# Performance work log

Measured on AMD Instinct MI355X. Metric: run time of the kernel, lower is better.

Reference implementation:

```python
import math
import jax, jax.numpy as jnp
from jax import lax
import numpy as np

D_MODEL = 1024
BATCH = 8
SEQ = 8192
DEPTH = 2

PLE_DIM = 256
D_FF = 2816
DA_QK_DIM = 64
DA_V_DIM = 2 * DA_QK_DIM
DA_HEADS = (D_MODEL // 2) // DA_V_DIM
DA_WIDTH = DA_HEADS * DA_V_DIM
SSM_GROUP = 16
SSM_WIDTH = D_MODEL // 4
SSM_GROUPS = SSM_WIDTH // SSM_GROUP
SSM_STATE = 64
SA_HEAD_DIM = 64
SA_WIDTH = D_MODEL // 4
SA_HEADS = SA_WIDTH // SA_HEAD_DIM
IDX_HEADS = 8
IDX_DIM = 32
TOPK_MAX = 256
REL_BUCKETS = 32
REL_MAX_DIST = 128
N_ATT_HEADS = DA_HEADS + SA_HEADS
Q_BLOCK = 128
D_MIX = DA_WIDTH + SSM_WIDTH + SA_WIDTH
ALPHA = (2 * DEPTH) ** 0.25
BETA = (8 * DEPTH) ** -0.25
LN_EPS = 1e-5
IN_SIZES = (DA_HEADS * 2 * DA_QK_DIM, DA_HEADS * 2 * DA_QK_DIM, DA_HEADS * DA_V_DIM,
            SSM_WIDTH,
            SA_HEADS * SA_HEAD_DIM, SA_HEAD_DIM, SA_HEAD_DIM,
            IDX_HEADS * IDX_DIM, IDX_DIM, IDX_HEADS)
IN_COLS = sum(IN_SIZES)


def layer_norm(x, g, b):
    xf = x.astype(jnp.float32)
    mu = xf.mean(-1, keepdims=True)
    var = jnp.square(xf - mu).mean(-1, keepdims=True)
    return ((xf - mu) * lax.rsqrt(var + LN_EPS) * g + b).astype(x.dtype)


def rms_norm(x, g):
    xf = x.astype(jnp.float32)
    return (xf * lax.rsqrt(jnp.mean(xf * xf, -1, keepdims=True) + LN_EPS) * g).astype(x.dtype)


def swiglu(x, w_gate, w_up, w_down):
    return (jax.nn.silu(x @ w_gate) * (x @ w_up)) @ w_down


def t5_bucket(rel):
    n = jnp.maximum(rel, 0)
    max_exact = REL_BUCKETS // 2
    nf = jnp.maximum(n, 1).astype(jnp.float32)
    large = max_exact + (jnp.log(nf / max_exact) / math.log(REL_MAX_DIST / max_exact)
                         * (REL_BUCKETS - max_exact)).astype(jnp.int32)
    large = jnp.minimum(large, REL_BUCKETS - 1)
    return jnp.where(n < max_exact, n, large)


def diff_attention(q, k, v, lam, bias_table):
    bsz, L, H = q.shape[0], q.shape[1], q.shape[2]
    nb = L // Q_BLOCK
    scale = DA_QK_DIM ** -0.5
    key_pos = jnp.arange(L)
    q_blocks = q.reshape(bsz, nb, Q_BLOCK, H, 2, DA_QK_DIM).swapaxes(0, 1)

    def block(args):
        qb, start = args
        qpos = start + jnp.arange(Q_BLOCK)
        rel = qpos[:, None] - key_pos[None, :]
        bias = bias_table[t5_bucket(rel)].transpose(2, 0, 1).astype(jnp.float32)
        s = jnp.einsum('bqhcd,bshcd->bhcqs', qb, k).astype(jnp.float32) * scale + bias[None, :, None]
        s = jnp.where(rel >= 0, s, -jnp.inf)
        pr = jax.nn.softmax(s, axis=-1)
        a = (pr[:, :, 0] - lam * pr[:, :, 1]).astype(v.dtype)
        return jnp.einsum('bhqs,bshe->bqhe', a, v)

    o = lax.map(block, (q_blocks, jnp.arange(nb) * Q_BLOCK))
    return o.swapaxes(0, 1).reshape(bsz, L, H, DA_V_DIM)


def _ssm_combine(e1, e2):
    a1r, a1i, b1r, b1i = e1
    a2r, a2i, b2r, b2i = e2
    return (a2r * a1r - a2i * a1i, a2r * a1i + a2i * a1r,
            a2r * b1r - a2i * b1i + b2r, a2r * b1i + a2i * b1r + b2i)


def s5_ssm(u, lam_re, lam_im, log_dt, b_re, b_im, c_re, c_im, d_skip, w_glu):
    f32 = jnp.float32
    bsz, L, _ = u.shape
    ug = u.reshape(bsz, L, SSM_GROUPS, SSM_GROUP).astype(f32)
    dt = jnp.exp(log_dt.astype(f32))[:, None]
    lr, li = lam_re.astype(f32), lam_im.astype(f32)
    mag = jnp.exp(lr * dt)
    ab_re, ab_im = mag * jnp.cos(li * dt), mag * jnp.sin(li * dt)
    den = lr * lr + li * li
    nr, ni = ab_re - 1.0, ab_im
    f_re, f_im = (nr * lr + ni * li) / den, (ni * lr - nr * li) / den
    br, bi = b_re.astype(f32), b_im.astype(f32)
    bb_re = f_re[..., None] * br - f_im[..., None] * bi
    bb_im = f_re[..., None] * bi + f_im[..., None] * br
    bu_re = jnp.einsum('gpc,blgc->blgp', bb_re, ug)
    bu_im = jnp.einsum('gpc,blgc->blgp', bb_im, ug)
    a_re = jnp.broadcast_to(ab_re, bu_re.shape)
    a_im = jnp.broadcast_to(ab_im, bu_re.shape)
    _, _, x_re, x_im = lax.associative_scan(_ssm_combine, (a_re, a_im, bu_re, bu_im), axis=1)
    y = (jnp.einsum('gcp,blgp->blgc', c_re.astype(f32), x_re)
         - jnp.einsum('gcp,blgp->blgc', c_im.astype(f32), x_im))
    y = y + d_skip.astype(f32).reshape(SSM_GROUPS, SSM_GROUP) * ug
    y = jax.nn.gelu(y.reshape(bsz, L, SSM_WIDTH))
    y = y * jax.nn.sigmoid(y @ w_glu.astype(f32))
    return y.astype(u.dtype)


def dsa_attention(q, k, v, qi, ki, wi, bias_table):
    bsz, L = q.shape[0], q.shape[1]
    topk = min(TOPK_MAX, L // 4)
    nb = L // Q_BLOCK
    key_pos = jnp.arange(L)
    scale = SA_HEAD_DIM ** -0.5
    w_scale = IDX_HEADS ** -0.5 * IDX_DIM ** -0.5

    def to_blocks(a):
        return a.reshape(bsz, nb, Q_BLOCK, *a.shape[2:]).swapaxes(0, 1)

    def block(args):
        qb, qib, wib, start = args
        qpos = start + jnp.arange(Q_BLOCK)
        iscore = jax.nn.relu(jnp.einsum('bqhd,bsd->bqhs', qib, ki).astype(jnp.float32))
        iscore = jnp.einsum('bqhs,bqh->bqs', iscore, wib.astype(jnp.float32) * w_scale)
        iscore = jnp.where(key_pos[None, :] <= qpos[:, None], iscore, -jnp.inf)
        _, idx = lax.top_k(iscore, topk)
        k_sel = jax.vmap(lambda kk, ii: kk[ii])(k, idx)
        v_sel = jax.vmap(lambda vv, ii: vv[ii])(v, idx)
        rel = qpos[None, :, None] - idx
        bias = bias_table[t5_bucket(rel)].transpose(0, 3, 1, 2).astype(jnp.float32)
        s = jnp.einsum('bqhd,bqkd->bhqk', qb, k_sel).astype(jnp.float32) * scale + bias
        s = jnp.where((rel >= 0)[:, None], s, -jnp.inf)
        pr = jax.nn.softmax(s, axis=-1).astype(v.dtype)
        return jnp.einsum('bhqk,bqkd->bqhd', pr, v_sel)

    o = lax.map(block, (to_blocks(q), to_blocks(qi), to_blocks(wi), jnp.arange(nb) * Q_BLOCK))
    return o.swapaxes(0, 1).reshape(bsz, L, SA_WIDTH)


def hybrid_mixer(x, w_in, w_o, lam_q1, lam_k1, lam_q2, lam_k2, lam_init, subln_g,
                 ssm_lam_re, ssm_lam_im, ssm_log_dt, ssm_b_re, ssm_b_im, ssm_c_re, ssm_c_im,
                 ssm_d, ssm_w_glu, rel_bias):
    bsz, L, _ = x.shape
    h = x @ w_in
    offsets = [int(o) for o in np.cumsum(IN_SIZES)[:-1]]
    da_q, da_k, da_v, ssm_u, sa_q, sa_k, sa_v, ix_q, ix_k, ix_w = jnp.split(h, offsets, axis=-1)
    lam = (jnp.exp(jnp.sum(lam_q1.astype(jnp.float32) * lam_k1))
           - jnp.exp(jnp.sum(lam_q2.astype(jnp.float32) * lam_k2)) + lam_init)
    o_da = diff_attention(da_q.reshape(bsz, L, DA_HEADS, 2, DA_QK_DIM),
                          da_k.reshape(bsz, L, DA_HEADS, 2, DA_QK_DIM),
                          da_v.reshape(bsz, L, DA_HEADS, DA_V_DIM),
                          lam, rel_bias[:, :DA_HEADS])
    o_da = (rms_norm(o_da, subln_g) * (1.0 - lam_init)).reshape(bsz, L, DA_WIDTH)
    o_ssm = s5_ssm(ssm_u, ssm_lam_re, ssm_lam_im, ssm_log_dt, ssm_b_re, ssm_b_im,
                   ssm_c_re, ssm_c_im, ssm_d, ssm_w_glu)
    o_sa = dsa_attention(sa_q.reshape(bsz, L, SA_HEADS, SA_HEAD_DIM), sa_k, sa_v,
                         ix_q.reshape(bsz, L, IDX_HEADS, IDX_DIM), ix_k, ix_w,
                         rel_bias[:, DA_HEADS:])
    return jnp.concatenate([o_da, o_ssm, o_sa], axis=-1) @ w_o


def setup_inputs(seed: int = 0) -> dict:
    key = jax.random.key(seed)
    ks = iter(jax.random.split(key, 40))
    f32 = jnp.float32

    def nrm(shape, scale):
        return jax.random.normal(next(ks), shape, f32) * scale

    def gain(shape):
        return 1.0 + nrm(shape, 0.02)

    N = DEPTH
    n_idx = jnp.arange(SSM_STATE, dtype=f32)
    log_dt = jax.random.uniform(next(ks), (N, SSM_GROUPS), f32, math.log(1e-3), math.log(1e-1))
    return {
        'x': nrm((BATCH, SEQ, D_MODEL), 1.0),
        'p': nrm((DEPTH, BATCH, SEQ, PLE_DIM), 1.0),
        'rel_bias': nrm((REL_BUCKETS, N_ATT_HEADS), 0.5),
        'ffn1_w_gate': nrm((N, D_MODEL, D_FF), D_MODEL ** -0.5),
        'ffn1_w_up': nrm((N, D_MODEL, D_FF), D_MODEL ** -0.5),
        'ffn1_w_down': nrm((N, D_FF, D_MODEL), D_FF ** -0.5 * BETA),
        'ln1_g': gain((N, D_MODEL)),
        'ln1_b': nrm((N, D_MODEL), 0.02),
        'w_in': nrm((N, D_MODEL, IN_COLS), D_MODEL ** -0.5),
        'w_o': nrm((N, D_MIX, D_MODEL), D_MIX ** -0.5 * BETA),
        'da_lam_q1': nrm((N, DA_QK_DIM), 0.1),
        'da_lam_k1': nrm((N, DA_QK_DIM), 0.1),
        'da_lam_q2': nrm((N, DA_QK_DIM), 0.1),
        'da_lam_k2': nrm((N, DA_QK_DIM), 0.1),
        'da_subln_g': gain((N, DA_V_DIM)),
        'ssm_lam_re': -0.5 + nrm((N, SSM_GROUPS, SSM_STATE), 0.01),
        'ssm_lam_im': jnp.pi * n_idx + nrm((N, SSM_GROUPS, SSM_STATE), 0.01),
        'ssm_log_dt': log_dt,
        'ssm_b_re': nrm((N, SSM_GROUPS, SSM_STATE, SSM_GROUP), (2.0 * SSM_GROUP) ** -0.5),
        'ssm_b_im': nrm((N, SSM_GROUPS, SSM_STATE, SSM_GROUP), (2.0 * SSM_GROUP) ** -0.5),
        'ssm_c_re': nrm((N, SSM_GROUPS, SSM_GROUP, SSM_STATE), SSM_STATE ** -0.5),
        'ssm_c_im': nrm((N, SSM_GROUPS, SSM_GROUP, SSM_STATE), SSM_STATE ** -0.5),
        'ssm_d': nrm((N, SSM_WIDTH), 1.0),
        'ssm_w_glu': nrm((N, SSM_WIDTH, SSM_WIDTH), SSM_WIDTH ** -0.5),
        'ln2_g': gain((N, D_MODEL)),
        'ln2_b': nrm((N, D_MODEL), 0.02),
# ... rest of the reference not shown
```

## Files before the change

### kernel.hip

```cpp
#include <hip/hip_runtime.h>
#include <hip/hip_cooperative_groups.h>
#include <stdint.h>
#include <math.h>
#include <stdio.h>
#include <string.h>
namespace cg = cooperative_groups;

#ifndef MULTI_LAUNCH
#define MULTI_LAUNCH 0
#endif

typedef unsigned short u16;
typedef __attribute__((ext_vector_type(8))) short bf16x8;
typedef __attribute__((ext_vector_type(4))) short s16x4;
typedef __attribute__((ext_vector_type(16))) float f32x16;
typedef __attribute__((ext_vector_type(4))) unsigned u32x4;
typedef __attribute__((ext_vector_type(2))) unsigned u32x2;

#define DI __device__ __forceinline__
#define MFMA32(a, b, c) __builtin_amdgcn_mfma_f32_32x32x16_bf16((a), (b), (c), 0, 0, 0)

constexpr int T_ = 65536;
constexpr int L_ = 8192;
constexpr int D_ = 1024;
// ... 81 lines not shown
DI void gemm_main(f32x16 (&acc)[2][2], GemmPre& R, const u16* __restrict__ A, int lda, const u16* __restrict__ B, int ldb, int K, u16* sm) {
  const int tid = tidx(), lane = tid & 63, wave = tid >> 6;
  const int wm = wave >> 1, wn = wave & 1, r = lane & 31, hh = lane >> 5;
  const int srow = tid >> 3, sk = (tid & 7) * 8;
  const u16* Ap = A + (size_t)srow * lda + sk;
  const u16* Bp = B + (size_t)srow * ldb + sk;
#define G_STORE(RA, RB, BUF) { u16* d_ = sm + (BUF) * 2 * GT_; _Pragma("unroll") for (int i = 0; i < 4; i++) { *(u32x4*)(d_ + (srow + i * 32) * GS_ + sk) = RA[i]; *(u32x4*)(d_ + GT_ + (srow + i * 32) * GS_ + sk) = RB[i]; } }
#define G_COMPUTE(BUF) { const u16* sA = sm + (BUF) * 2 * GT_; const u16* sB = sA + GT_; \
    _Pragma("unroll") for (int ks = 0; ks < 4; ks++) { \
      const bf16x8 fa0 = *(const bf16x8*)(sA + (wm * 64 + r) * GS_ + ks * 16 + hh * 8); \
      const bf16x8 fa1 = *(const bf16x8*)(sA + (wm * 64 + 32 + r) * GS_ + ks * 16 + hh * 8); \
      const bf16x8 fb0 = *(const bf16x8*)(sB + (wn * 64 + r) * GS_ + ks * 16 + hh * 8); \
      const bf16x8 fb1 = *(const bf16x8*)(sB + (wn * 64 + 32 + r) * GS_ + ks * 16 + hh * 8); \
      acc[0][0] = MFMA32(fa0, fb0, acc[0][0]); acc[0][1] = MFMA32(fa0, fb1, acc[0][1]); \
      acc[1][0] = MFMA32(fa1, fb0, acc[1][0]); acc[1][1] = MFMA32(fa1, fb1, acc[1][1]); } }
  const int nk = K >> 6;
  __syncthreads();
  G_STORE(R.a0, R.b0, 0)
  G_LOAD(R.a0, R.b0, 2)
  __syncthreads();
  int kt = 0;
#pragma unroll 1
  for (; kt + 4 < nk; kt += 2) {
    G_COMPUTE(0)
    G_STORE(R.a1, R.b1, 1)
    __syncthreads();
    G_LOAD(R.a1, R.b1, kt + 3)
    G_COMPUTE(1)
    G_STORE(R.a0, R.b0, 0)
    __syncthreads();
    G_LOAD(R.a0, R.b0, kt + 4)
  }
  G_COMPUTE(0)
  G_STORE(R.a1, R.b1, 1)
  __syncthreads();
  G_LOAD(R.a1, R.b1, kt + 3)
  G_COMPUTE(1)
  G_STORE(R.a0, R.b0, 0)
  __syncthreads();
  G_COMPUTE(0)
  G_STORE(R.a1, R.b1, 1)
  __syncthreads();
  G_COMPUTE(1)
#undef G_STORE
#undef G_COMPUTE
}
#undef G_LOAD

DI bool tile_at(int it, int bid, int nb, int TM, int TN, int& tm, int& tn) {
  if ((nb & 7) == 0 && (TM & 63) == 0) {
    const int xcd = bid & 7, lw = bid >> 3, nlw = nb >> 3;
    const int lt = lw + it * nlw, per = (TM >> 3) * TN;
    if (lt >= per) return false;
    const int g = lt / (8 * TN), rem = lt - g * 8 * TN;
    tn = rem >> 3; tm = xcd * (TM >> 3) + g * 8 + (rem & 7);
    return true;
  } else {
    const int t = bid + it * nb;
    if (t >= TM * TN) return false;
    tn = t / TM; tm = t - tn * TM;
    return true;
  }
}

template <class AF, class BF, class EPI>
DI void gemm_phase(int TM, int TN, int K, int lda, int ldb, AF a_of, BF b_of, EPI epi, int bid, int nb, u16* sm) {
  GemmPre R;
  int tm, tn;
  bool have = tile_at(0, bid, nb, TM, TN, tm, tn);
  if (have) gemm_prefetch(R, a_of(tm), lda, b_of(tn), ldb);
  for (int it = 0; have; it++) {
    f32x16 acc[2][2] = {{zero16(), zero16()}, {zero16(), zero16()}};
    gemm_main(acc, R, a_of(tm), lda, b_of(tn), ldb, K, sm);
    int tm2 = 0, tn2 = 0;
    const bool have2 = tile_at(it + 1, bid, nb, TM, TN, tm2, tn2);
    if (have2) gemm_prefetch(R, a_of(tm2), lda, b_of(tn2), ldb);
    epi(acc, tm, tn);
    have = have2; tm = tm2; tn = tn2;
  }
}

DI void transpose_job(const float* __restrict__ src, int K, int N, u16* __restrict__ dst, int mode, int bid, int nb, float* tile) {
  const int tid = tidx();
  const int tk = K >> 6, tn = (N + 63) >> 6;
  for (int t = bid; t < tk * tn; t += nb) {
    const int k0 = (t % tk) * 64, n0 = (t / tk) * 64;
    __syncthreads();
#pragma unroll 4
    for (int i = 0; i < 16; i++) {
      const int k = i * 4 + (tid >> 6), n = tid & 63;
      tile[k * 65 + n] = (n0 + n < N) ? src[(size_t)(k0 + k) * N + n0 + n] : 0.f;
    }
    __syncthreads();
#pragma unroll 4
    for (int i = 0; i < 16; i++) {
      const int n = i * 4 + (tid >> 6), k = tid & 63;
      const int ng = n0 + n;
      if (ng < N) {
        int row = ng;
        if (mode == 1) row = (ng >> 5) * 64 + (ng & 31);
        else if (mode == 2) row = (ng >> 5) * 64 + 32 + (ng & 31);
        dst[(size_t)row * K + k0 + k] = f2bf(tile[k * 65 + n]);
      }
    }
  }
}

DI void phase_prep(const Params& P, int bid, int nb, char* smem) {
// ... 160 lines not shown
DI void phase_w_in(const u16* __restrict__ Xb, const u16* __restrict__ Win, char* mb, int bid, int nb, u16* sm) {
  const int lane = tidx() & 63, wave = tidx() >> 6, wm = wave >> 1, wn = wave & 1, r = lane & 31, hh = lane >> 5;
  u16* Qd = (u16*)(mb + M_QD); u16* Kd = (u16*)(mb + M_KD); u16* Vt = (u16*)(mb + M_VT); float* U = (float*)(mb + M_U);
  u16* Qs = (u16*)(mb + M_QS); u16* Qi = (u16*)(mb + M_QI); u16* Ks = (u16*)(mb + M_KS); u16* Vs = (u16*)(mb + M_VS);
  u16* Ki = (u16*)(mb + M_KI); float* Wi = (float*)(mb + M_WI);
  gemm_phase(512, 20, 1024, 1024, 1024,
    [&](int tm) { return Xb + (size_t)tm * 128 * 1024; }, [&](int tn) { return Win + (size_t)tn * 128 * 1024; },
    [&](f32x16 (&acc)[2][2], int tm, int tn) {
#pragma unroll
    for (int ni = 0; ni < 2; ni++) {
      const int c0 = tn * 128 + wn * 64 + ni * 32;
      const int c = c0 + r;
#pragma unroll
      for (int mi = 0; mi < 2; mi++) {
        const int rowb = tm * 128 + wm * 64 + mi * 32;
        if (c0 >= 1024 && c0 < 1536) {
          const int cc = c - 1024, head = cc >> 7, dv = cc & 127;
          const int b = rowb >> 13, t0 = rowb & 8191;
#pragma unroll
          for (int g4 = 0; g4 < 4; g4++) {
            uint2 v = make_uint2(pack2(acc[mi][ni][4 * g4], acc[mi][ni][4 * g4 + 1]), pack2(acc[mi][ni][4 * g4 + 2], acc[mi][ni][4 * g4 + 3]));
            const int tt = t0 + 8 * g4 + 4 * hh;
            *(uint2*)(Vt + ((size_t)(((b * 4 + head) * 128 + (tt >> 6)) * 128 + dv)) * 64 + (tt & 63)) = v;
          }
        } else {
#pragma unroll
          for (int i = 0; i < 16; i++) {
            const size_t row = rowb + crow(i, hh);
            const float v = acc[mi][ni][i];
            if (c0 < 512) Qd[row * 512 + c] = f2bf(v);
            else if (c0 < 1024) {
              const int cc = c - 512;
              Kd[((size_t)((((int)(row >> 13) * 4 + (cc >> 7)) * 2 + ((cc >> 6) & 1))) * L_ + (row & 8191)) * 64 + (cc & 63)] = f2bf(v);
            }
            else if (c0 < 1792) U[row * 256 + (c - 1536)] = v;
            else if (c0 < 2048) Qs[row * 256 + (c - 1792)] = f2bf(v);
            else if (c0 < 2112) Ks[row * 64 + (c - 2048)] = f2bf(v);
            else if (c0 < 2176) Vs[row * 64 + (c - 2112)] = f2bf(v);
            else if (c0 < 2432) Qi[row * 256 + (c - 2176)] = f2bf(v);
            else if (c0 < 2464) Ki[row * 32 + (c - 2432)] = f2bf(v);
            else if (c0 == 2464) { if (r < 8) Wi[row * 8 + r] = v * 0.0625f; }
          }
        }
      }
    }
  }, bid, nb, sm);
}

DI void phase_ln(float* x, u16* __restrict__ xb, const float* __restrict__ g, const float* __restrict__ bta, int bid, int nb) {
  const int lane = tidx() & 63, wave = tidx() >> 6;
  float4 gg[4], bb[4];
#pragma unroll
  for (int i = 0; i < 4; i++) { gg[i] = *(const float4*)(g + i * 256 + lane * 4); bb[i] = *(const float4*)(bta + i * 256 + lane * 4); }
  for (int row = bid * 4 + wave; row < T_; row += nb * 4) {
    float4 v[4];
#pragma unroll
    for (int i = 0; i < 4; i++) v[i] = *(const float4*)(x + (size_t)row * 1024 + i * 256 + lane * 4);
    float s = 0.f;
#pragma unroll
    for (int i = 0; i < 4; i++) s += v[i].x + v[i].y + v[i].z + v[i].w;
    const float mu = wave_sum(s) * (1.f / 1024.f);
    float q = 0.f;
#pragma unroll
    for (int i = 0; i < 4; i++) { v[i].x -= mu; v[i].y -= mu; v[i].z -= mu; v[i].w -= mu; q += v[i].x * v[i].x + v[i].y * v[i].y + v[i].z * v[i].z + v[i].w * v[i].w; }
    const float rs = rsqrtf(wave_sum(q) * (1.f / 1024.f) + LN_EPS_);
#pragma unroll
    for (int i = 0; i < 4; i++) {
      float4 o;
      o.x = v[i].x * rs * gg[i].x + bb[i].x; o.y = v[i].y * rs * gg[i].y + bb[i].y;
      o.z = v[i].z * rs * gg[i].z + bb[i].z; o.w = v[i].w * rs * gg[i].w + bb[i].w;
      *(float4*)(x + (size_t)row * 1024 + i * 256 + lane * 4) = o;
      *(uint2*)(xb + (size_t)row * 1024 + i * 256 + lane * 4) = make_uint2(pack2(o.x, o.y), pack2(o.z, o.w));
    }
  }
}

DI float gelu_tanh(float x) { const float u = 0.7978845608028654f * (x + 0.044715f * x * x * x); return 0.5f * x * (1.f + tanhf(u)); }

template <bool OUT>
DI void ssm_scan(const Params& P, int layer, int widx, char* mb) {
  const int lane = tidx() & 63;
  const int b = widx >> 8, g = (widx >> 4) & 15, ch = widx & 15;
  const int gi = (layer * 16 + g) * 64 + lane;
  const float4 ca = ((const float4*)(WS(P) + OFF_COEFA))[gi];
  const float2* cbp = (const float2*)(WS(P) + OFF_COEFB) + (size_t)gi * 16;
  float bre[16], bim[16];
#pragma unroll
  for (int c = 0; c < 16; c++) { float2 t = cbp[c]; bre[c] = t.x; bim[c] = t.y; }
  const float* U = (const float*)(mb + M_U);
  float2* Send = (float2*)(mb + M_SEND);
  const size_t sbase = (size_t)((b * 16 + g) * 16) * 64 + lane;
  float xr = 0.f, xi = 0.f;
  float cre[16], cim[16];
  float dsk = 0.f;
  int mych = 0;
  if (OUT) {
    for (int j = 0; j < ch; j++) {
      const float2 e = Send[sbase + (size_t)j * 64];
      const float nr = ca.z * xr - ca.w * xi + e.x, ni = ca.z * xi + ca.w * xr + e.y;
      xr = nr; xi = ni;
    }
#pragma unroll
    for (int c = 0; c < 16; c++) {
      cre[c] = INP(P, 20)[((size_t)(layer * 16 + g) * 16 + c) * 64 + lane];
      cim[c] = INP(P, 21)[((size_t)(layer * 16 + g) * 16 + c) * 64 + lane];
    }
    mych = ((lane >> 5) & 1) * 8 + ((lane >> 4) & 1) * 4 + ((lane >> 3) & 1) * 2 + ((lane >> 2) & 1);
    dsk = INP(P, 22)[layer * 256 + g * 16 + mych];
  }
  u16* Yg = (u16*)(mb + M_YG);
  const size_t tok0 = (size_t)b * L_ + ch * 512;
  const float* ub = U + (tok0 + (lane >> 2)) * 256 + g * 16 + (lane & 3) * 4;
  float4 cur = *(const float4*)ub;
#pragma unroll 1
  for (int blk = 0; blk < 32; blk++) {
    const float4 nxt = *(const float4*)(ub + (size_t)min(blk + 1, 31) * 16 * 256);
#pragma unroll
  for (int s16 = 0; s16 < 16; s16++) {
    const int t = blk * 16 + s16;
    float uu[16];
#pragma unroll
    for (int c = 0; c < 16; c++) {
      const float comp = ((c & 3) == 0) ? cur.x : ((c & 3) == 1) ? cur.y : ((c & 3) == 2) ? cur.z : cur.w;
      uu[c] = __int_as_float(__builtin_amdgcn_readlane(__float_as_int(comp), 4 * s16 + (c >> 2)));
    }
    float br = 0.f, bi = 0.f;
#pragma unroll
    for (int c = 0; c < 16; c++) { br += bre[c] * uu[c]; bi += bim[c] * uu[c]; }
    const float nr = ca.x * xr - ca.y * xi + br, ni = ca.x * xi + ca.y * xr + bi;
    xr = nr; xi = ni;
    if (OUT) {
      float v[16];
#pragma unroll
      for (int c = 0; c < 16; c++) v[c] = cre[c] * xr - cim[c] * xi;
      const bool b5 = lane & 32, b4 = lane & 16, b3 = lane & 8, b2 = lane & 4;
      float v8[8], v4[4], v2[2], v1;
#pragma unroll
      for (int i = 0; i < 8; i++) { const float snd = b5 ? v[i] : v[i + 8]; const float rcv = __shfl_xor(snd, 32); v8[i] = (b5 ? v[i + 8] : v[i]) + rcv; }
#pragma unroll
      for (int i = 0; i < 4; i++) { const float snd = b4 ? v8[i] : v8[i + 4]; const float rcv = __shfl_xor(snd, 16); v4[i] = (b4 ? v8[i + 4] : v8[i]) + rcv; }
#pragma unroll
      for (int i = 0; i < 2; i++) { const float snd = b3 ? v4[i] : v4[i + 2]; const float rcv = __shfl_xor(snd, 8); v2[i] = (b3 ? v4[i + 2] : v4[i]) + rcv; }
      { const float snd = b2 ? v2[0] : v2[1]; const float rcv = __shfl_xor(snd, 4); v1 = (b2 ? v2[1] : v2[0]) + rcv; }
      v1 += __shfl_xor(v1, 2);
      v1 += __shfl_xor(v1, 1);
      float um = uu[0];
#pragma unroll
      for (int c = 1; c < 16; c++) um = (mych == c) ? uu[c] : um;
      const float y = gelu_tanh(v1 + dsk * um);
      if ((lane & 3) == 0) Yg[(tok0 + t) * 256 + g * 16 + mych] = f2bf(y);
    }
  }
    cur = nxt;
  }
  if (!OUT) Send[sbase + (size_t)ch * 64] = make_float2(xr, xi);
}

constexpr int KS_ = 72, VS_ = 68;
DI void da_item(const Params& P, int layer, int b, int h, int qt, char* mb, char* smem) {
  const int tid = tidx(), lane = tid & 63, wave = tid >> 6, r = lane & 31, hh = lane >> 5;
  u16* sK = (u16*)smem;
  u16* sV = sK + 64 * KS_;
  float* sbias = (float*)(sV + 128 * VS_);
  u16* sQw = (u16*)(smem + 28672) + (tidx() >> 6) * 32 * KS_;
  const u16* Qd = (const u16*)(mb + M_QD); const u16* Kd = (const u16*)(mb + M_KD); const u16* Vt = (const u16*)(mb + M_VT);
  u16* CC = (u16*)(WS(P) + OFF_CC);
  const int q0 = qt * 128, qw = q0 + wave * 32, qp = qw + r;
  const size_t tokq = (size_t)b * L_ + qp;
  __syncthreads();
  if (tid < 129) sbias[tid] = ((const float*)(WS(P) + OFF_BIAS))[h * 129 + tid] * LOG2E_;
  __syncthreads();
  const float bfar = sbias[128];
  const float SC = 0.125f * LOG2E_;
  const int nkt = (q0 + 128) >> 6;
  const float lam = ((const float*)(WS(P) + OFF_LAM))[layer];
  const int krow_l = tid >> 3, kch = (tid & 7) * 8;
#pragma unroll 1
  for (int c = 0; c < 2; c++) {
#pragma unroll
    for (int ks = 0; ks < 4; ks++) *(bf16x8*)(sQw + r * KS_ + ks * 16 + hh * 8) = *(const bf16x8*)(Qd + tokq * 512 + h * 128 + c * 64 + ks * 16 + hh * 8);
    f32x16 o[4] = {zero16(), zero16(), zero16(), zero16()};
    float m = -INFINITY, l = 0.f;
    const u16* Kbase = Kd + ((size_t)(((b * 4 + h) * 2 + c)) * L_ + krow_l) * 64 + kch;
    const u16* Vbase = Vt + ((size_t)((b * 4 + h) * 128) * 128 + krow_l) * 64 + kch;
    u32x4 rk[2], rv[4];
#pragma unroll
    for (int i = 0; i < 2; i++) rk[i] = *(const u32x4*)(Kbase + (size_t)(i * 32) * 64);
#pragma unroll
    for (int i = 0; i < 4; i++) rv[i] = *(const u32x4*)(Vbase + (size_t)(i * 32) * 64);
#pragma unroll 1
    for (int kt = 0; kt < nkt; kt++) {
      __syncthreads();
#pragma unroll
      for (int i = 0; i < 2; i++) *(u32x4*)(sK + (krow_l + i * 32) * KS_ + kch) = rk[i];
#pragma unroll
      for (int i = 0; i < 4; i++) {
        u32x2* d = (u32x2*)(sV + (krow_l + i * 32) * VS_ + kch);
        u32x2 lo2, hi2; lo2.x = rv[i].x; lo2.y = rv[i].y; hi2.x = rv[i].z; hi2.y = rv[i].w;
        d[0] = lo2; d[1] = hi2;
      }
      __syncthreads();
      {
        const int ktn = min(kt + 1, nkt - 1);
#pragma unroll
        for (int i = 0; i < 2; i++) rk[i] = *(const u32x4*)(Kbase + (size_t)(ktn * 64 + i * 32) * 64);
// ... 99 lines not shown
        for (int g4 = 0; g4 < 4; g4++) {
          const int dv = dt * 32 + 8 * g4 + 4 * hh;
          const float4 gv = *(const float4*)(sg + dt * 32 + 8 * g4);
          uint2 w = make_uint2(pack2(o[dt][4 * g4] * rn * gv.x, o[dt][4 * g4 + 1] * rn * gv.y),
                               pack2(o[dt][4 * g4 + 2] * rn * gv.z, o[dt][4 * g4 + 3] * rn * gv.w));
          *(uint2*)(obase + dv - 4 * hh) = w;
        }
    }
  }
}

DI unsigned sortkey(float f) { const unsigned u = __float_as_uint(f + 0.f); return u ^ (((unsigned)((int)u >> 31)) | 0x80000000u); }

DI void dsa_item(const Params& P, int layer, int b, int qt, char* mb, char* smem) {
  const int tid = tidx(), lane = tid & 63, wave = tid >> 6, r = lane & 31, hh = lane >> 5;
  unsigned* hist = (unsigned*)smem;
  float* sP = (float*)smem;
  float* sQ = (float*)(smem + 16384);
  u16* sidx = (u16*)(smem + 32896);
  unsigned* meta = (unsigned*)(smem + 49280);
  float* sbias = (float*)(smem + 50304);
  const u16* Qi = (const u16*)(mb + M_QI); const u16* Ki = (const u16*)(mb + M_KI); const float* Wi = (const float*)(mb + M_WI);
  const u16* Qs = (const u16*)(mb + M_QS); const u16* Ks = (const u16*)(mb + M_KS); const u16* Vs = (const u16*)(mb + M_VS);
  u16* CC = (u16*)(WS(P) + OFF_CC);
  const int q0 = qt * 32;
  const int qp = q0 + r;
  const size_t tokb = (size_t)b * L_;
  const int nk32 = qt + 1;
  const bool radix = (q0 >= 256);
  __syncthreads();
  for (int i = tid; i < 4 * 129; i += 256) sbias[i] = ((const float*)(WS(P) + OFF_BIAS))[4 * 129 + i];
  meta[tid] = (tid >= 32 && tid < 64) ? 256u : 0u;
  char* sQi = smem + 52384;
  float* sWi = (float*)(smem + 69280);
  constexpr int CAPL_ = 64;
  unsigned* lK = (unsigned*)smem;
  u16* lI = (u16*)(smem + 32 * CAPL_ * 4);
  {
    const int row = tid >> 3, ch = tid & 7;
    const uint4* src = (const uint4*)(Qi + (tokb + q0 + row) * 256 + ch * 32);
    uint4* dst = (uint4*)(sQi + row * 528 + ch * 64);
    dst[0] = src[0]; dst[1] = src[1]; dst[2] = src[2]; dst[3] = src[3];
    sWi[tid] = Wi[(tokb + q0) * 8 + tid];
  }
  int pass = radix ? 0 : 4;
  bool fast = false;
#pragma unroll 1
  while (true) {
    __syncthreads();
    if (pass < 4) { for (int i = tid; i < 32 * 257; i += 256) hist[i] = 0u; }
    __syncthreads();
    const unsigned pref = meta[r];
    const unsigned krem = meta[32 + r];
    bf16x8 nf0 = {0, 0, 0, 0, 0, 0, 0, 0}, nf1 = {0, 0, 0, 0, 0, 0, 0, 0};
    if (wave < nk32) {
      nf0 = *(const bf16x8*)(Ki + (tokb + wave * 32 + r) * 32 + hh * 8);
      nf1 = *(const bf16x8*)(Ki + (tokb + wave * 32 + r) * 32 + 16 + hh * 8);
    }
#pragma unroll 1
    for (int kt = wave; kt < nk32; kt += 4) {
      const bf16x8 kf0 = nf0, kf1 = nf1;
      if (kt + 4 < nk32) {
        nf0 = *(const bf16x8*)(Ki + (tokb + (kt + 4) * 32 + r) * 32 + hh * 8);
        nf1 = *(const bf16x8*)(Ki + (tokb + (kt + 4) * 32 + r) * 32 + 16 + hh * 8);
      }
      f32x16 sc = zero16();
#pragma unroll 4
      for (int hd = 0; hd < 8; hd++) {
        const bf16x8 q0f = *(const bf16x8*)(sQi + r * 528 + hd * 64 + hh * 16);
        const bf16x8 q1f = *(const bf16x8*)(sQi + r * 528 + hd * 64 + 32 + hh * 16);
        const float w = sWi[r * 8 + hd];
        f32x16 s = MFMA32(kf0, q0f, zero16());
        s = MFMA32(kf1, q1f, s);
#pragma unroll
        for (int i = 0; i < 16; i++) sc[i] += __int_as_float(max(__float_as_int(s[i]), 0)) * w;
      }
      const int lim = (kt == qt) ? qp : 0x7fffffff;
      if (pass == 0) {
#pragma unroll
        for (int i = 0; i < 16; i++) {
          const int kp = kt * 32 + crow(i, hh);
          const unsigned key = sortkey(sc[i]);
          const unsigned bin = (kp <= lim) ? (key >> 24) : 256u;
          atomicAdd(&hist[r * 257 + bin], 1u);
        }
      } else if (pass < 4) {
        const int sh = 24 - 8 * pass;
#pragma unroll
        for (int i = 0; i < 16; i++) {
          const int kp = kt * 32 + crow(i, hh);
          const unsigned key = sortkey(sc[i]);
          if ((key >> (sh + 8)) == pref && kp <= lim) atomicAdd(&hist[r * 257 + ((key >> sh) & 255u)], 1u);
        }
      } else if (pass == 5) {
        unsigned mc = 0u, ms = 0u;
        unsigned keys[16];
#pragma unroll
        for (int i = 0; i < 16; i++) {
          const int kp = kt * 32 + crow(i, hh);
          keys[i] = sortkey(sc[i]);
          const unsigned bt = keys[i] >> 16;
          const bool valid = (kp <= lim);
          ms |= (valid && bt > pref) ? (1u << i) : 0u;
          mc |= (valid && bt == pref) ? (1u << i) : 0u;
        }
        unsigned base_c = 0u, base_s = 0u;
        if (mc) base_c = atomicAdd(&meta[128 + r], (unsigned)__popc(mc));
        if (ms) base_s = atomicAdd(&meta[64 + r], (unsigned)__popc(ms));
#pragma unroll
        for (int i = 0; i < 16; i++) {
          const int kp = kt * 32 + crow(i, hh);
          if ((mc >> i) & 1u) {
            const unsigned cp = base_c + (unsigned)__popc(mc & ((1u << i) - 1u));
            if (cp < (unsigned)CAPL_) { lK[r * CAPL_ + cp] = keys[i]; lI[r * CAPL_ + cp] = (u16)kp; }
          }
          if ((ms >> i) & 1u) {
            const unsigned pos = base_s + (unsigned)__popc(ms & ((1u << i) - 1u));
            if (pos < 256u) sidx[r * 256 + pos] = (u16)kp;
          }
        }
      } else {
#pragma unroll
        for (int i = 0; i < 16; i++) {
          const int kp = kt * 32 + crow(i, hh);
          const unsigned key = sortkey(sc[i]);
          bool sel = (kp <= lim);
          if (radix) {
            sel = sel && (key >= pref);
            if (sel && key == pref) sel = atomicAdd(&meta[96 + r], 1u) < krem;
          }
          if (sel) { const unsigned pos = atomicAdd(&meta[64 + r], 1u); if (pos < 256u) sidx[r * 256 + pos] = (u16)kp; }
        }
      }
    }
    __syncthreads();
    if (pass < 4) {
      for (int j = 0; j < 8; j++) {
        const int qq = wave * 8 + j;
        const unsigned k = meta[32 + qq];
        unsigned c4[4]; unsigned tot = 0;
#pragma unroll
        for (int e = 0; e < 4; e++) { c4[e] = hist[qq * 257 + 255 - 4 * lane - e]; tot += c4[e]; }
        unsigned incl = tot;
        for (int o = 1; o < 64; o <<= 1) { const unsigned t = __shfl_up(incl, o); if (lane >= o) incl += t; }
        unsigned run = incl - tot;
#pragma unroll
        for (int e = 0; e < 4; e++) {
          if (run < k && run + c4[e] >= k) {
            meta[qq] = (meta[qq] << 8) | (unsigned)(255 - 4 * lane - e); meta[32 + qq] = k - run;
            if (pass == 1 && c4[e] > (unsigned)CAPL_) meta[192] = 1u;
          }
          run += c4[e];
        }
      }
    }
    if (pass >= 4) break;
    if (pass == 1) { __syncthreads(); fast = (meta[192] == 0u); pass = fast ? 5 : 2; } else pass++;
  }
  __syncthreads();
  if (fast) {
#pragma unroll 1
    for (int j = 0; j < 8; j++) {
      const int qq = wave * 8 + j;
      const int c = min((int)meta[128 + qq], CAPL_);
      const unsigned k = meta[32 + qq];
      const bool in = lane < c;
      const unsigned mykey = in ? lK[qq * CAPL_ + lane] : 0u;
      const unsigned myidx = in ? (unsigned)lI[qq * CAPL_ + lane] : 0u;
      unsigned rank = 0u;
      for (int t = 0; t < c; t++) {
        const unsigned ok = __shfl(mykey, t);
        rank += (ok > mykey || (ok == mykey && t < lane)) ? 1u : 0u;
      }
      const bool sel = in && (rank < k);
      const unsigned long long m = __ballot(sel);
      const unsigned base = meta[64 + qq];
      if (sel) {
        const unsigned pos = base + (unsigned)__popcll(m & ((1ull << lane) - 1ull));
        if (pos < 256u) sidx[qq * 256 + pos] = (u16)myidx;
      }
      __builtin_amdgcn_wave_barrier();
      if (lane == 0) meta[64 + qq] = base + (unsigned)__popcll(m);
    }
    __syncthreads();
  }
  float* myP = sP + wave * 1024;
// ... 40 lines not shown
      sc[rd][0] = valid ? d.x * 0.125f + sbias[0 * 129 + dist] : -INFINITY;
      sc[rd][1] = valid ? d.y * 0.125f + sbias[1 * 129 + dist] : -INFINITY;
      sc[rd][2] = valid ? d.z * 0.125f + sbias[2 * 129 + dist] : -INFINITY;
      sc[rd][3] = valid ? d.w * 0.125f + sbias[3 * 129 + dist] : -INFINITY;
    }
#pragma unroll
    for (int hd = 0; hd < 4; hd++) {
      float mx = fmaxf(fmaxf(sc[0][hd], sc[1][hd]), fmaxf(sc[2][hd], sc[3][hd]));
      mx = wave_max(mx);
      float sm = 0.f;
#pragma unroll
      for (int rd = 0; rd < 4; rd++) { sc[rd][hd] = __expf(sc[rd][hd] - mx); sm += sc[rd][hd]; }
      sm = wave_sum(sm);
      const float inv = 1.f / sm;
#pragma unroll
      for (int rd = 0; rd < 4; rd++) sc[rd][hd] *= inv;
    }
#pragma unroll
    for (int rd = 0; rd < 4; rd++) *(float4*)(myP + (rd * 64 + lane) * 4) = make_float4(sc[rd][0], sc[rd][1], sc[rd][2], sc[rd][3]);
    __syncthreads();
    const int g = lane >> 3, c8 = lane & 7;
    float acc[32];
#pragma unroll
    for (int i = 0; i < 32; i++) acc[i] = 0.f;
#pragma unroll 16
    for (int it = 0; it < 32; it++) {
      const int jj = it * 8 + g;
      const int kidx = (jj < n) ? (int)sidx[qq * 256 + jj] : 0;
      const float4 pj = *(const float4*)(myP + jj * 4);
      const u32x4 vv = *(const u32x4*)(Vs + (tokb + kidx) * 64 + c8 * 8);
      const float vf[8] = {bf2f((u16)(vv.x & 0xffff)), bf2f((u16)(vv.x >> 16)), bf2f((u16)(vv.y & 0xffff)), bf2f((u16)(vv.y >> 16)),
                           bf2f((u16)(vv.z & 0xffff)), bf2f((u16)(vv.z >> 16)), bf2f((u16)(vv.w & 0xffff)), bf2f((u16)(vv.w >> 16))};
#pragma unroll
      for (int e = 0; e < 8; e++) {
        acc[0 * 8 + e] += pj.x * vf[e]; acc[1 * 8 + e] += pj.y * vf[e];
        acc[2 * 8 + e] += pj.z * vf[e]; acc[3 * 8 + e] += pj.w * vf[e];
      }
    }
    const bool b5 = lane & 32, b4 = lane & 16, b3 = lane & 8;
    float w16[16], w8[8], w4[4];
#pragma unroll
    for (int i = 0; i < 16; i++) { const float snd = b5 ? acc[i] : acc[i + 16]; const float rcv = __shfl_xor(snd, 32); w16[i] = (b5 ? acc[i + 16] : acc[i]) + rcv; }
#pragma unroll
    for (int i = 0; i < 8; i++) { const float snd = b4 ? w16[i] : w16[i + 8]; const float rcv = __shfl_xor(snd, 16); w8[i] = (b4 ? w16[i + 8] : w16[i]) + rcv; }
#pragma unroll
    for (int i = 0; i < 4; i++) { const float snd = b3 ? w8[i] : w8[i + 4]; const float rcv = __shfl_xor(snd, 8); w4[i] = (b3 ? w8[i + 4] : w8[i]) + rcv; }
    const int hd = (b5 ? 2 : 0) + (b4 ? 1 : 0);
    *(uint2*)(CC + tok * 1024 + 768 + hd * 64 + c8 * 8 + (b3 ? 4 : 0)) = make_uint2(pack2(w4[0], w4[1]), pack2(w4[2], w4[3]));
  }
}

DI void phase_mix1(const Params& P, int layer, int bid, int nb, char* smem) {
  char* mb = WS(P) + OFF_H;
  for (int w = bid * 4 + (tidx() >> 6); w < 2048; w += nb * 4) ssm_scan<false>(P, layer, w, mb);
  for (int j = 0;; j++) {
    const int idx = (j & 1) ? (j * nb + (nb - 1 - bid)) : (j * nb + bid);
    if (j * nb >= 2048) break;
    if (idx >= 2048) continue;
    const int qt = 255 - (idx >> 3), b = idx & 7;
    dsa_item(P, layer, b, qt, mb, smem);
  }
  for (int j = 0;; j++) {
    const int idx = (j & 1) ? (j * nb + (nb - 1 - bid)) : (j * nb + bid);
    if (j * nb >= 2048) break;
    if (idx >= 2048) continue;
    const int qt = 63 - (idx >> 5), bh = idx & 31;
    da_item(P, layer, bh >> 2, bh & 3, qt, mb, smem);
  }
}

DI void phase_mix2(const Params& P, int layer, int bid, int nb, char* smem) {
  char* mb = WS(P) + OFF_H;
  for (int w = bid * 4 + (tidx() >> 6); w < 2048; w += nb * 4) ssm_scan<true>(P, layer, w, mb);
}

DI void run_phase(const Params& P, int ph, int bid, int nb, char* smem) {
  char* ws = WS(P);
  u16* sm = (u16*)smem;
  if (ph == 0) { phase_prep(P, bid, nb, smem); return; }
  const int l = (ph - 1) / 12, s = (ph - 1) % 12;
  u16* Xb = (u16*)(ws + OFF_XB);
  u16* H = (u16*)(ws + OFF_H);
  u16* CC = (u16*)(ws + OFF_CC);
  float* X = OUTP(P);
  switch (s) {
    case 0: phase_ffn_up(Xb, (const u16*)(ws + OFF_WGU1 + l * SZ_WGU), H, bid, nb, sm); break;
    case 1: phase_ffn_down(H, (const u16*)(ws + OFF_WD1 + l * SZ_WD), (l == 0) ? INP(P, 0) : (const float*)X, X, nullptr, bid, nb, sm); break;
    case 2: phase_ln(X, Xb, INP(P, 6) + l * 1024, INP(P, 7) + l * 1024, bid, nb); break;
    case 3: phase_w_in(Xb, (const u16*)(ws + OFF_WIN + l * SZ_WIN), ws + OFF_H, bid, nb, sm); break;
    case 4: phase_mix1(P, l, bid, nb, smem); break;
    case 5: phase_mix2(P, l, bid, nb, smem); break;
    case 6: phase_glu((const u16*)(ws + OFF_H + M_YG), (const u16*)(ws + OFF_WGLU + l * SZ_WGLU), CC, bid, nb, sm); break;
    case 7: phase_w_o(CC, (const u16*)(ws + OFF_WO + l * SZ_WO), X, bid, nb, sm); break;
    case 8: phase_ln(X, Xb, INP(P, 24) + l * 1024, INP(P, 25) + l * 1024, bid, nb); break;
    case 9:
      phase_ffn_up(Xb, (const u16*)(ws + OFF_WGU2 + l * SZ_WGU), H, bid, nb, sm);
      phase_ple(Xb, (const u16*)(ws + OFF_WPG + l * SZ_WPG), (const u16*)(ws + OFF_PB) + (size_t)l * T_ * 256, (const u16*)(ws + OFF_WPP + l * SZ_WPP), CC, bid, nb, sm);
      break;
    case 10: phase_ffn_down(H, (const u16*)(ws + OFF_WD2 + l * SZ_WD), X, X, CC, bid, nb, sm); break;
    case 11: phase_ln(X, Xb, INP(P, 31) + l * 1024, INP(P, 32) + l * 1024, bid, nb); break;
  }
}

constexpr int NPHASES = 25;

__global__ void __launch_bounds__(256, 2) mega(Params P, int ph0, int ph1) {
  extern __shared__ __attribute__((aligned(16))) char smem[];
  cg::grid_group grid = cg::this_grid();
  const int bid = blockIdx.x, nb = gridDim.x;
#ifndef DUP_MASK
#define DUP_MASK 0
#endif
#define PHASE(k) if (ph0 <= (k) && (k) < ph1) { \
    if ((k) > 0 && ((DUP_MASK >> (((k) - 1) % 12)) & 1)) { run_phase(P, (k), bid, nb, smem); grid.sync(); } \
    run_phase(P, (k), bid, nb, smem); if ((k) + 1 < ph1) grid.sync(); }
  PHASE(0) PHASE(1) PHASE(2) PHASE(3) PHASE(4) PHASE(5) PHASE(6) PHASE(7) PHASE(8) PHASE(9) PHASE(10) PHASE(11) PHASE(12)
  PHASE(13) PHASE(14) PHASE(15) PHASE(16) PHASE(17) PHASE(18) PHASE(19) PHASE(20) PHASE(21) PHASE(22) PHASE(23) PHASE(24)
#undef PHASE
}

extern "C" void kernel_launch(void* const* d_in, const int* in_sizes, int n_in, void* d_out, int out_size, void* d_ws, size_t ws_size, hipStream_t stream) {
  static int grid_blocks = 0;
  if (grid_blocks == 0) {
    if (n_in != 33 || ws_size < WS_END) { fprintf(stderr, "kernel_launch: need 33 inputs and %zu bytes of ws (got %d, %zu)\n", (size_t)WS_END, n_in, ws_size); grid_blocks = -1; return; }
    int dev = 0, cus = 0, per_cu = 0;
    (void)hipGetDevice(&dev);
// ... 26 lines not shown
```

Measured before the change: 18.84 ms.

## Use MFMA for SSM output projection, batch LN rows, double DSA indexer tiles

The SSM scan now stores 16 steps of complex state into per-wave shared memory. It then computes the C projection for those steps with f32 16x16x4 MFMA, replacing the per-step shuffle-reduction tree and scalar stores, and writes packed outputs with the skip term. LayerNorm handles four rows per wave so the shuffle reductions interleave. The DSA indexer scoring loop processes two key tiles per iteration with deeper prefetch. GEMM tile swizzle groups are narrowed from 8 to 4 M-tiles. These are several unrelated changes, and the shared-memory staging in the scan adds LDS traffic and a dependency on the smem layout.

```diff
diff --git a/kernel.hip b/kernel.hip
--- a/kernel.hip
+++ b/kernel.hip
@@ -157,8 +157,8 @@
     const int xcd = bid & 7, lw = bid >> 3, nlw = nb >> 3;
     const int lt = lw + it * nlw, per = (TM >> 3) * TN;
     if (lt >= per) return false;
-    const int g = lt / (8 * TN), rem = lt - g * 8 * TN;
-    tn = rem >> 3; tm = xcd * (TM >> 3) + g * 8 + (rem & 7);
+    const int g = lt / (4 * TN), rem = lt - g * 4 * TN;
+    tn = rem >> 2; tm = xcd * (TM >> 3) + g * 4 + (rem & 3);
     return true;
   } else {
     const int t = bid + it * nb;
@@ -425,34 +425,59 @@
   float4 gg[4], bb[4];
 #pragma unroll
   for (int i = 0; i < 4; i++) { gg[i] = *(const float4*)(g + i * 256 + lane * 4); bb[i] = *(const float4*)(bta + i * 256 + lane * 4); }
-  for (int row = bid * 4 + wave; row < T_; row += nb * 4) {
-    float4 v[4];
-#pragma unroll
-    for (int i = 0; i < 4; i++) v[i] = *(const float4*)(x + (size_t)row * 1024 + i * 256 + lane * 4);
-    float s = 0.f;
-#pragma unroll
-    for (int i = 0; i < 4; i++) s += v[i].x + v[i].y + v[i].z + v[i].w;
-    const float mu = wave_sum(s) * (1.f / 1024.f);
-    float q = 0.f;
-#pragma unroll
-    for (int i = 0; i < 4; i++) { v[i].x -= mu; v[i].y -= mu; v[i].z -= mu; v[i].w -= mu; q += v[i].x * v[i].x + v[i].y * v[i].y + v[i].z * v[i].z + v[i].w * v[i].w; }
-    const float rs = rsqrtf(wave_sum(q) * (1.f / 1024.f) + LN_EPS_);
-#pragma unroll
-    for (int i = 0; i < 4; i++) {
-      float4 o;
-      o.x = v[i].x * rs * gg[i].x + bb[i].x; o.y = v[i].y * rs * gg[i].y + bb[i].y;
-      o.z = v[i].z * rs * gg[i].z + bb[i].z; o.w = v[i].w * rs * gg[i].w + bb[i].w;
-      *(float4*)(x + (size_t)row * 1024 + i * 256 + lane * 4) = o;
-      *(uint2*)(xb + (size_t)row * 1024 + i * 256 + lane * 4) = make_uint2(pack2(o.x, o.y), pack2(o.z, o.w));
+  constexpr int RB = 4;
+  for (int row0 = (bid * 4 + wave) * RB; row0 < T_; row0 += nb * 4 * RB) {
+    float4 v[RB][4];
+#pragma unroll
+    for (int rr = 0; rr < RB; rr++)
+#pragma unroll
+      for (int i = 0; i < 4; i++) v[rr][i] = *(const float4*)(x + (size_t)(row0 + rr) * 1024 + i * 256 + lane * 4);
+    float s[RB], q[RB];
+#pragma unroll
+    for (int rr = 0; rr < RB; rr++) {
+      s[rr] = 0.f;
+#pragma unroll
+      for (int i = 0; i < 4; i++) s[rr] += v[rr][i].x + v[rr][i].y + v[rr][i].z + v[rr][i].w;
+    }
+#pragma unroll
+    for (int o = 32; o > 0; o >>= 1)
+#pragma unroll
+      for (int rr = 0; rr < RB; rr++) s[rr] += __shfl_xor(s[rr], o);
+#pragma unroll
+    for (int rr = 0; rr < RB; rr++) {
+      const float mu = s[rr] * (1.f / 1024.f);
+      q[rr] = 0.f;
+#pragma unroll
+      for (int i = 0; i < 4; i++) {
+        v[rr][i].x -= mu; v[rr][i].y -= mu; v[rr][i].z -= mu; v[rr][i].w -= mu;
+        q[rr] += v[rr][i].x * v[rr][i].x + v[rr][i].y * v[rr][i].y + v[rr][i].z * v[rr][i].z + v[rr][i].w * v[rr][i].w;
+      }
+    }
+#pragma unroll
+    for (int o = 32; o > 0; o >>= 1)
+#pragma unroll
+      for (int rr = 0; rr < RB; rr++) q[rr] += __shfl_xor(q[rr], o);
+#pragma unroll
+    for (int rr = 0; rr < RB; rr++) {
+      const float rs = rsqrtf(q[rr] * (1.f / 1024.f) + LN_EPS_);
+#pragma unroll
+      for (int i = 0; i < 4; i++) {
+        float4 o;
+        o.x = v[rr][i].x * rs * gg[i].x + bb[i].x; o.y = v[rr][i].y * rs * gg[i].y + bb[i].y;
+        o.z = v[rr][i].z * rs * gg[i].z + bb[i].z; o.w = v[rr][i].w * rs * gg[i].w + bb[i].w;
+        *(float4*)(x + (size_t)(row0 + rr) * 1024 + i * 256 + lane * 4) = o;
+        *(uint2*)(xb + (size_t)(row0 + rr) * 1024 + i * 256 + lane * 4) = make_uint2(pack2(o.x, o.y), pack2(o.z, o.w));
+      }
     }
   }
 }
 
 DI float gelu_tanh(float x) { const float u = 0.7978845608028654f * (x + 0.044715f * x * x * x); return 0.5f * x * (1.f + tanhf(u)); }
 
+typedef __attribute__((ext_vector_type(4))) float f32x4;
 template <bool OUT>
-DI void ssm_scan(const Params& P, int layer, int widx, char* mb) {
-  const int lane = tidx() & 63;
+DI void ssm_scan(const Params& P, int layer, int widx, char* mb, char* smem) {
+  const int lane = tidx() & 63, wave = tidx() >> 6;
   const int b = widx >> 8, g = (widx >> 4) & 15, ch = widx & 15;
   const int gi = (layer * 16 + g) * 64 + lane;
   const float4 ca = ((const float4*)(WS(P) + OFF_COEFA))[gi];
@@ -464,22 +489,24 @@
   float2* Send = (float2*)(mb + M_SEND);
   const size_t sbase = (size_t)((b * 16 + g) * 16) * 64 + lane;
   float xr = 0.f, xi = 0.f;
-  float cre[16], cim[16];
-  float dsk = 0.f;
-  int mych = 0;
+  float am[32];
+  float4 dsk4 = make_float4(0.f, 0.f, 0.f, 0.f);
+  float* Xs = (float*)smem + wave * (128 * 17);
+  const int lm = lane & 15, lq = lane >> 4;
   if (OUT) {
     for (int j = 0; j < ch; j++) {
       const float2 e = Send[sbase + (size_t)j * 64];
       const float nr = ca.z * xr - ca.w * xi + e.x, ni = ca.z * xi + ca.w * xr + e.y;
       xr = nr; xi = ni;
     }
-#pragma unroll
-    for (int c = 0; c < 16; c++) {
-      cre[c] = INP(P, 20)[((size_t)(layer * 16 + g) * 16 + c) * 64 + lane];
-      cim[c] = INP(P, 21)[((size_t)(layer * 16 + g) * 16 + c) * 64 + lane];
-    }
-    mych = ((lane >> 5) & 1) * 8 + ((lane >> 4) & 1) * 4 + ((lane >> 3) & 1) * 2 + ((lane >> 2) & 1);
-    dsk = INP(P, 22)[layer * 256 + g * 16 + mych];
+    const float* cre = INP(P, 20) + ((size_t)(layer * 16 + g) * 16 + lm) * 64;
+    const float* cim = INP(P, 21) + ((size_t)(layer * 16 + g) * 16 + lm) * 64;
+#pragma unroll
+    for (int kb = 0; kb < 32; kb++) {
+      const int kk = 4 * kb + lq;
+      am[kb] = (kb < 16) ? cre[kk] : -cim[kk - 64];
+    }
+    dsk4 = *(const float4*)(INP(P, 22) + layer * 256 + g * 16 + 4 * lq);
   }
   u16* Yg = (u16*)(mb + M_YG);
   const size_t tok0 = (size_t)b * L_ + ch * 512;
@@ -489,41 +516,38 @@
   for (int blk = 0; blk < 32; blk++) {
     const float4 nxt = *(const float4*)(ub + (size_t)min(blk + 1, 31) * 16 * 256);
 #pragma unroll
-  for (int s16 = 0; s16 < 16; s16++) {
-    const int t = blk * 16 + s16;
-    float uu[16];
-#pragma unroll
-    for (int c = 0; c < 16; c++) {
-      const float comp = ((c & 3) == 0) ? cur.x : ((c & 3) == 1) ? cur.y : ((c & 3) == 2) ? cur.z : cur.w;
-      uu[c] = __int_as_float(__builtin_amdgcn_readlane(__float_as_int(comp), 4 * s16 + (c >> 2)));
-    }
-    float br = 0.f, bi = 0.f;
-#pragma unroll
-    for (int c = 0; c < 16; c++) { br += bre[c] * uu[c]; bi += bim[c] * uu[c]; }
-    const float nr = ca.x * xr - ca.y * xi + br, ni = ca.x * xi + ca.y * xr + bi;
-    xr = nr; xi = ni;
+    for (int s16 = 0; s16 < 16; s16++) {
+      float uu[16];
+#pragma unroll
+      for (int c = 0; c < 16; c++) {
+        const float comp = ((c & 3) == 0) ? cur.x : ((c & 3) == 1) ? cur.y : ((c & 3) == 2) ? cur.z : cur.w;
+        uu[c] = __int_as_float(__builtin_amdgcn_readlane(__float_as_int(comp), 4 * s16 + (c >> 2)));
+      }
+      float br4[4] = {0.f, 0.f, 0.f, 0.f}, bi4[4] = {0.f, 0.f, 0.f, 0.f};
+#pragma unroll
+      for (int c = 0; c < 16; c++) { br4[c & 3] += bre[c] * uu[c]; bi4[c & 3] += bim[c] * uu[c]; }
+      const float br = (br4[0] + br4[1]) + (br4[2] + br4[3]), bi = (bi4[0] + bi4[1]) + (bi4[2] + bi4[3]);
+      const float nr = ca.x * xr - ca.y * xi + br, ni = ca.x * xi + ca.y * xr + bi;
+      xr = nr; xi = ni;
+      if (OUT) { Xs[lane * 17 + s16] = xr; Xs[(64 + lane) * 17 + s16] = xi; }
+    }
     if (OUT) {
-      float v[16];
-#pragma unroll
-      for (int c = 0; c < 16; c++) v[c] = cre[c] * xr - cim[c] * xi;
-      const bool b5 = lane & 32, b4 = lane & 16, b3 = lane & 8, b2 = lane & 4;
-      float v8[8], v4[4], v2[2], v1;
-#pragma unroll
-      for (int i = 0; i < 8; i++) { const float snd = b5 ? v[i] : v[i + 8]; const float rcv = __shfl_xor(snd, 32); v8[i] = (b5 ? v[i + 8] : v[i]) + rcv; }
-#pragma unroll
-      for (int i = 0; i < 4; i++) { const float snd = b4 ? v8[i] : v8[i + 4]; const float rcv = __shfl_xor(snd, 16); v4[i] = (b4 ? v8[i + 4] : v8[i]) + rcv; }
-#pragma unroll
-      for (int i = 0; i < 2; i++) { const float snd = b3 ? v4[i] : v4[i + 2]; const float rcv = __shfl_xor(snd, 8); v2[i] = (b3 ? v4[i + 2] : v4[i]) + rcv; }
-      { const float snd = b2 ? v2[0] : v2[1]; const float rcv = __shfl_xor(snd, 4); v1 = (b2 ? v2[1] : v2[0]) + rcv; }
-      v1 += __shfl_xor(v1, 2);
-      v1 += __shfl_xor(v1, 1);
-      float um = uu[0];
-#pragma unroll
-      for (int c = 1; c < 16; c++) um = (mych == c) ? uu[c] : um;
-      const float y = gelu_tanh(v1 + dsk * um);
-      if ((lane & 3) == 0) Yg[(tok0 + t) * 256 + g * 16 + mych] = f2bf(y);
-    }
-  }
+      __builtin_amdgcn_wave_barrier();
+      f32x4 acc = {0.f, 0.f, 0.f, 0.f}, acc2 = {0.f, 0.f, 0.f, 0.f};
+#pragma unroll
+      for (int kb = 0; kb < 32; kb += 2) {
+        const float bv0 = Xs[(4 * kb + lq) * 17 + lm], bv1 = Xs[(4 * kb + 4 + lq) * 17 + lm];
+        acc = __builtin_amdgcn_mfma_f32_16x16x4f32(am[kb], bv0, acc, 0, 0, 0);
+        acc2 = __builtin_amdgcn_mfma_f32_16x16x4f32(am[kb + 1], bv1, acc2, 0, 0, 0);
+      }
+      acc += acc2;
+      __builtin_amdgcn_wave_barrier();
+      const size_t tok = tok0 + blk * 16 + lm;
+      const float4 u4 = *(const float4*)(U + tok * 256 + g * 16 + 4 * lq);
+      const float y0 = gelu_tanh(acc[0] + dsk4.x * u4.x), y1 = gelu_tanh(acc[1] + dsk4.y * u4.y);
+      const float y2 = gelu_tanh(acc[2] + dsk4.z * u4.z), y3 = gelu_tanh(acc[3] + dsk4.w * u4.w);
+      *(uint2*)(Yg + tok * 256 + g * 16 + 4 * lq) = make_uint2(pack2(y0, y1), pack2(y2, y3));
+    }
     cur = nxt;
   }
   if (!OUT) Send[sbase + (size_t)ch * 64] = make_float2(xr, xi);
@@ -729,30 +753,7 @@
     __syncthreads();
     const unsigned pref = meta[r];
     const unsigned krem = meta[32 + r];
-    bf16x8 nf0 = {0, 0, 0, 0, 0, 0, 0, 0}, nf1 = {0, 0, 0, 0, 0, 0, 0, 0};
-    if (wave < nk32) {
-      nf0 = *(const bf16x8*)(Ki + (tokb + wave * 32 + r) * 32 + hh * 8);
-      nf1 = *(const bf16x8*)(Ki + (tokb + wave * 32 + r) * 32 + 16 + hh * 8);
-    }
-#pragma unroll 1
-    for (int kt = wave; kt < nk32; kt += 4) {
-      const bf16x8 kf0 = nf0, kf1 = nf1;
-      if (kt + 4 < nk32) {
-        nf0 = *(const bf16x8*)(Ki + (tokb + (kt + 4) * 32 + r) * 32 + hh * 8);
-        nf1 = *(const bf16x8*)(Ki + (tokb + (kt + 4) * 32 + r) * 32 + 16 + hh * 8);
-      }
-      f32x16 sc = zero16();
-#pragma unroll 4
-      for (int hd = 0; hd < 8; hd++) {
-        const bf16x8 q0f = *(const bf16x8*)(sQi + r * 528 + hd * 64 + hh * 16);
-        const bf16x8 q1f = *(const bf16x8*)(sQi + r * 528 + hd * 64 + 32 + hh * 16);
-        const float w = sWi[r * 8 + hd];
-        f32x16 s = MFMA32(kf0, q0f, zero16());
-        s = MFMA32(kf1, q1f, s);
-#pragma unroll
-        for (int i = 0; i < 16; i++) sc[i] += __int_as_float(max(__float_as_int(s[i]), 0)) * w;
-      }
-      const int lim = (kt == qt) ? qp : 0x7fffffff;
+    auto elems = [&](const f32x16& sc, const int kt, const int lim) __attribute__((always_inline)) {
       if (pass == 0) {
 #pragma unroll
         for (int i = 0; i < 16; i++) {
@@ -809,6 +810,44 @@
           if (sel) { const unsigned pos = atomicAdd(&meta[64 + r], 1u); if (pos < 256u) sidx[r * 256 + pos] = (u16)kp; }
         }
       }
+    };
+    const int klast = nk32 - 1;
+    bf16x8 nA0 = {0, 0, 0, 0, 0, 0, 0, 0}, nA1 = nA0, nB0 = nA0, nB1 = nA0;
+    if (wave < nk32) {
+      const int ka = wave, kb2 = min(wave + 4, klast);
+      nA0 = *(const bf16x8*)(Ki + (tokb + ka * 32 + r) * 32 + hh * 8);
+      nA1 = *(const bf16x8*)(Ki + (tokb + ka * 32 + r) * 32 + 16 + hh * 8);
+      nB0 = *(const bf16x8*)(Ki + (tokb + kb2 * 32 + r) * 32 + hh * 8);
+      nB1 = *(const bf16x8*)(Ki + (tokb + kb2 * 32 + r) * 32 + 16 + hh * 8);
+    }
+#pragma unroll 1
+    for (int kt = wave; kt < nk32; kt += 8) {
+      const bf16x8 kA0 = nA0, kA1 = nA1, kB0 = nB0, kB1 = nB1;
+      {
+        const int ka = min(kt + 8, klast), kb2 = min(kt + 12, klast);
+        nA0 = *(const bf16x8*)(Ki + (tokb + ka * 32 + r) * 32 + hh * 8);
+        nA1 = *(const bf16x8*)(Ki + (tokb + ka * 32 + r) * 32 + 16 + hh * 8);
+        nB0 = *(const bf16x8*)(Ki + (tokb + kb2 * 32 + r) * 32 + hh * 8);
+        nB1 = *(const bf16x8*)(Ki + (tokb + kb2 * 32 + r) * 32 + 16 + hh * 8);
+      }
+      f32x16 scA = zero16(), scB = zero16();
+#pragma unroll 2
+      for (int hd = 0; hd < 8; hd++) {
+        const bf16x8 q0f = *(const bf16x8*)(sQi + r * 528 + hd * 64 + hh * 16);
+        const bf16x8 q1f = *(const bf16x8*)(sQi + r * 528 + hd * 64 + 32 + hh * 16);
+        const float w = sWi[r * 8 + hd];
+        f32x16 sa = MFMA32(kA0, q0f, zero16());
+        f32x16 sb = MFMA32(kB0, q0f, zero16());
+        sa = MFMA32(kA1, q1f, sa);
+        sb = MFMA32(kB1, q1f, sb);
+#pragma unroll
+        for (int i = 0; i < 16; i++) {
+          scA[i] += __int_as_float(max(__float_as_int(sa[i]), 0)) * w;
+          scB[i] += __int_as_float(max(__float_as_int(sb[i]), 0)) * w;
+        }
+      }
+      elems(scA, kt, (kt == qt) ? qp : 0x7fffffff);
+      if (kt + 4 < nk32) elems(scB, kt + 4, (kt + 4 == qt) ? qp : 0x7fffffff);
     }
     __syncthreads();
     if (pass < 4) {
@@ -955,7 +994,7 @@
 
 DI void phase_mix1(const Params& P, int layer, int bid, int nb, char* smem) {
   char* mb = WS(P) + OFF_H;
-  for (int w = bid * 4 + (tidx() >> 6); w < 2048; w += nb * 4) ssm_scan<false>(P, layer, w, mb);
+  for (int w = bid * 4 + (tidx() >> 6); w < 2048; w += nb * 4) ssm_scan<false>(P, layer, w, mb, smem);
   for (int j = 0;; j++) {
     const int idx = (j & 1) ? (j * nb + (nb - 1 - bid)) : (j * nb + bid);
     if (j * nb >= 2048) break;
@@ -974,7 +1013,7 @@
 
 DI void phase_mix2(const Params& P, int layer, int bid, int nb, char* smem) {
   char* mb = WS(P) + OFF_H;
-  for (int w = bid * 4 + (tidx() >> 6); w < 2048; w += nb * 4) ssm_scan<true>(P, layer, w, mb);
+  for (int w = bid * 4 + (tidx() >> 6); w < 2048; w += nb * 4) ssm_scan<true>(P, layer, w, mb, smem);
 }
 
 DI void run_phase(const Params& P, int ph, int bid, int nb, char* smem) {
```

Result: faster. 18.22 ms (-3.3%).
